# Optimization experiments

Measured on AMD Instinct MI355X. Metric: run time of the kernel, lower is better.

## Reference

```python
import jax, jax.numpy as jnp
from jax import lax
import numpy as np

D_MODEL = 2048
BATCH = 4
SEQ = 4096
DEPTH = 4

PLE_DIM = 256
D_FF = 4 * D_MODEL
EPS = 1e-6
NEG = -1e30
FORCE_BONUS = 1e6

LRU_WIDTH = D_MODEL // 2
LRU_HEADS = 16
LRU_HEAD_DIM = LRU_WIDTH // LRU_HEADS
CONV_WIDTH = 4
LRU_C = 8.0
POOL_WIDTH = D_MODEL // 2
POOL_WINDOWS = (2, 4, 8, 16)
POOL_GROUPS = len(POOL_WINDOWS)
POOL_GROUP_DIM = POOL_WIDTH // POOL_GROUPS
AB_IN = 2 * LRU_WIDTH + POOL_WIDTH
AB_MIX = LRU_WIDTH + POOL_WIDTH

N_HEADS = 16
HEAD_DIM = D_MODEL // N_HEADS
N_KV = 4
HPG = N_HEADS // N_KV
KV_WIDTH = N_KV * HEAD_DIM
CMP_LEN = 32
CMP_STRIDE = 16
CMP_HIDDEN = 512
SEL_LEN = 64
SEL_TOPN = 16
WINDOW = 512
N_BRANCH = 3
Q_BLOCK = 32
C_MIX = N_HEADS * HEAD_DIM
C_IN = C_MIX + 6 * KV_WIDTH + N_BRANCH * N_HEADS

N_EVEN = (DEPTH + 1) // 2
N_ODD = DEPTH // 2


def rmsnorm(x, g):
    xf = x.astype(jnp.float32)
    y = xf * lax.rsqrt(jnp.mean(xf * xf, axis=-1, keepdims=True) + EPS)
    return (y * g.astype(jnp.float32)).astype(x.dtype)


def alibi_slopes():
    h = jnp.arange(1, N_HEADS + 1, dtype=jnp.float32)
    return jnp.exp2(-8.0 * h / N_HEADS).reshape(N_KV, HPG)


def causal_conv(x, w, b):
    S = x.shape[1]
    xp = jnp.pad(x, ((0, 0), (CONV_WIDTH - 1, 0), (0, 0)))
    out = b
    for k in range(CONV_WIDTH):
        out = out + xp[:, k:k + S] * w[k]
    return out


def _lin_combine(c1, c2):
    a1, b1 = c1
    a2, b2 = c2
    return a1 * a2, a2 * b1 + b2


def rg_lru(x, w_r, b_r, w_i, b_i, lam):
    B, S, W = x.shape
    xf = x.astype(jnp.float32)
    xh = xf.reshape(B, S, LRU_HEADS, LRU_HEAD_DIM)
    r = jax.nn.sigmoid(jnp.einsum('bshi,hij->bshj', xh, w_r.astype(jnp.float32)).reshape(B, S, W) + b_r.astype(jnp.float32))
    i = jax.nn.sigmoid(jnp.einsum('bshi,hij->bshj', xh, w_i.astype(jnp.float32)).reshape(B, S, W) + b_i.astype(jnp.float32))
    log_a = -LRU_C * r * jax.nn.softplus(-lam.astype(jnp.float32))
    a = jnp.exp(log_a)
    bvals = jnp.sqrt(-jnp.expm1(2.0 * log_a)) * (i * xf)
    _, h = lax.associative_scan(_lin_combine, (a, bvals), axis=1)
    return h.astype(x.dtype)


def pool_mixer(u, w, scale):
    B, S, _ = u.shape
    ug = u.astype(jnp.float32).reshape(B, S, POOL_GROUPS, POOL_GROUP_DIM)
    cs = jnp.cumsum(ug, axis=1)
    t = jnp.arange(S)
    outs = []
    for g, win in enumerate(POOL_WINDOWS):
        c = cs[:, :, g]
        prev = jnp.pad(c, ((0, 0), (win, 0), (0, 0)))[:, :S]
        cnt = jnp.minimum(t + 1, win).astype(jnp.float32)[None, :, None]
        outs.append((c - prev) / cnt - ug[:, :, g])
    d = jnp.stack(outs, axis=2)
    y = jnp.einsum('bsgi,gij->bsgj', d, w.astype(jnp.float32)).reshape(B, S, POOL_WIDTH)
    return (y * scale.astype(jnp.float32)).astype(u.dtype)


def ab_mixer(hn, w_in, conv_w, conv_b, w_r, b_r, w_i, b_i, lam, pool_w, pool_scale, w_out):
    z = hn @ w_in
    xr, gate, u = jnp.split(z, [LRU_WIDTH, 2 * LRU_WIDTH], axis=-1)
    xr = causal_conv(xr, conv_w, conv_b)
    y_lru = rg_lru(xr, w_r, b_r, w_i, b_i, lam) * jax.nn.gelu(gate)
    y_pool = pool_mixer(u, pool_w, pool_scale)
    return jnp.concatenate([y_lru, y_pool], axis=-1) @ w_out


def compress(kv, pos, w1, w2):
    S = kv.shape[1]
    n_cmp = (S - CMP_LEN) // CMP_STRIDE + 1
    idx = jnp.arange(n_cmp)[:, None] * CMP_STRIDE + jnp.arange(CMP_LEN)[None, :]
    blocks = kv[:, idx] + pos[None, None, :, None, :]
    hid = jax.nn.gelu(jnp.einsum('bnlgd,ldf->bngf', blocks, w1))
    return jnp.einsum('bngf,fd->bngd', hid, w2)


def nsa_mixer(hn, w_in, pos_k, w1_k, w2_k, pos_v, w1_v, w2_v, w_out):
    B, S, _ = hn.shape
    z = hn @ w_in
    splits = np.cumsum([C_MIX] + [KV_WIDTH] * 6).tolist()
    q, kc, vc, ks, vs, kw, vw, gl = jnp.split(z, splits, axis=-1)
    q = q.reshape(B, S, N_KV, HPG, HEAD_DIM) * (HEAD_DIM ** -0.5)
    kv_shape = (B, S, N_KV, HEAD_DIM)
    kc, vc, ks, vs, kw, vw = [a.reshape(kv_shape) for a in (kc, vc, ks, vs, kw, vw)]
    gates = jax.nn.sigmoid(gl.astype(jnp.float32)).reshape(B, S, N_BRANCH, N_KV, HPG)

    k_cmp = compress(kc, pos_k, w1_k, w2_k).astype(jnp.float32)
    v_cmp = compress(vc, pos_v, w1_v, w2_v).astype(jnp.float32)
    n_cmp = k_cmp.shape[1]
    n_sel = S // SEL_LEN
    top_n = min(SEL_TOPN, n_sel)
    cmp_start = jnp.arange(n_cmp) * CMP_STRIDE
    cmp_end = cmp_start + CMP_LEN - 1
    sel_start = jnp.arange(n_sel) * SEL_LEN
    ov = ((cmp_start[:, None] < sel_start[None, :] + SEL_LEN) & (cmp_start[:, None] + CMP_LEN > sel_start[None, :])).astype(jnp.float32)
    ks_blocks = ks.reshape(B, n_sel, SEL_LEN, N_KV, HEAD_DIM).transpose(0, 3, 1, 2, 4)
    vs_blocks = vs.reshape(B, n_sel, SEL_LEN, N_KV, HEAD_DIM).transpose(0, 3, 1, 2, 4)
    kw_pad = jnp.pad(kw, ((0, 0), (WINDOW, 0), (0, 0), (0, 0)))
    vw_pad = jnp.pad(vw, ((0, 0), (WINDOW, 0), (0, 0), (0, 0)))
    slopes = alibi_slopes()
    n_qblk = S // Q_BLOCK
    q_blocks = q.reshape(B, n_qblk, Q_BLOCK, N_KV, HPG, HEAD_DIM).swapaxes(0, 1)
    g_blocks = gates.reshape(B, n_qblk, Q_BLOCK, N_BRANCH, N_KV, HPG).swapaxes(0, 1)
    bi = jnp.arange(B)[:, None, None, None]
    gi = jnp.arange(N_KV)[None, :, None, None]
    jj = jnp.arange(n_sel)

    def one_block(args):
        blk, qb, gb = args
        t0 = blk * Q_BLOCK
        t = t0 + jnp.arange(Q_BLOCK)
        qf = qb.astype(jnp.float32)
        dist_c = (t[:, None] - cmp_end[None, :]).astype(jnp.float32)
        valid_c = dist_c >= 0
        s_c = jnp.einsum('bqghd,bngd->bghqn', qf, k_cmp) - slopes[None, :, :, None, None] * dist_c
        s_c = jnp.where(valid_c, s_c, NEG)
        p_c = jnp.where(valid_c, jax.nn.softmax(s_c, axis=-1), 0.0)
        o_c = jnp.einsum('bghqn,bngd->bqghd', p_c, v_cmp)
        imp = jnp.einsum('bghqn,nm->bgqm', p_c, ov)
        cur = t // SEL_LEN
        forced = (jj[None, :] == 0) | (jj[None, :] == cur[:, None]) | (jj[None, :] == cur[:, None] - 1)
        causal_s = sel_start[None, :] <= t[:, None]
        imp = jnp.where(forced, imp + FORCE_BONUS, imp)
        imp = jnp.where(causal_s, imp, NEG)
        _, idx = lax.top_k(imp, top_n)
        k_g = ks_blocks[bi, gi, idx].astype(jnp.float32)
        v_g = vs_blocks[bi, gi, idx].astype(jnp.float32)
        pos = idx[..., None] * SEL_LEN + jnp.arange(SEL_LEN)
        dist_s = (t[None, None, :, None, None] - pos).astype(jnp.float32)[:, :, None]
        s_s = jnp.einsum('bqghd,bgqnkd->bghqnk', qf, k_g) - slopes[None, :, :, None, None, None] * dist_s
        s_s = jnp.where(dist_s >= 0, s_s, NEG).reshape(B, N_KV, HPG, Q_BLOCK, top_n * SEL_LEN)
        p_s = jax.nn.softmax(s_s, axis=-1).reshape(B, N_KV, HPG, Q_BLOCK, top_n, SEL_LEN)
        o_s = jnp.einsum('bghqnk,bgqnkd->bqghd', p_s, v_g)
        kwb = lax.dynamic_slice_in_dim(kw_pad, t0, WINDOW + Q_BLOCK, axis=1).astype(jnp.float32)
        vwb = lax.dynamic_slice_in_dim(vw_pad, t0, WINDOW + Q_BLOCK, axis=1).astype(jnp.float32)
        s_pos = t0 - WINDOW + jnp.arange(WINDOW + Q_BLOCK)
        dist_w = t[:, None] - s_pos[None, :]
        valid_w = (dist_w >= 0) & (dist_w < WINDOW) & (s_pos[None, :] >= 0)
        s_w = jnp.einsum('bqghd,bkgd->bghqk', qf, kwb) - slopes[None, :, :, None, None] * dist_w.astype(jnp.float32)
        p_w = jax.nn.softmax(jnp.where(valid_w, s_w, NEG), axis=-1)
        o_w = jnp.einsum('bghqk,bkgd->bqghd', p_w, vwb)
        o = gb[:, :, 0, :, :, None] * o_c + gb[:, :, 1, :, :, None] * o_s + gb[:, :, 2, :, :, None] * o_w
        return o.astype(hn.dtype)

    o = lax.map(one_block, (jnp.arange(n_qblk), q_blocks, g_blocks))
    o = o.swapaxes(0, 1).reshape(B, S, C_MIX)
    return o @ w_out


def setup_inputs(seed: int = 0) -> dict:
    key = jax.random.key(seed)
    keys = iter(jax.random.split(key, 48))

    def nrm(shape, scale):
        return jax.random.normal(next(keys), shape, jnp.float32) * scale

    def gain(shape):
        return 1.0 + nrm(shape, 0.05)

    u = jax.random.uniform(next(keys), (N_EVEN, LRU_WIDTH), jnp.float32, 0.9, 0.999)
    s = u ** (1.0 / LRU_C)
    lam = jnp.log(s) - jnp.log1p(-s)
    return {
        'x': nrm((BATCH, SEQ, D_MODEL), 1.0),
        'p': nrm((DEPTH, BATCH, SEQ, PLE_DIM), 1.0),
        'ln_mix_g': gain((DEPTH, D_MODEL)),
        'ab_w_in': nrm((N_EVEN, D_MODEL, AB_IN), D_MODEL ** -0.5),
        'ab_conv_w': nrm((N_EVEN, CONV_WIDTH, LRU_WIDTH), CONV_WIDTH ** -0.5),
        'ab_conv_b': nrm((N_EVEN, LRU_WIDTH), 0.01),
        'ab_w_rgate': nrm((N_EVEN, LRU_HEADS, LRU_HEAD_DIM, LRU_HEAD_DIM), LRU_HEAD_DIM ** -0.5),
        'ab_b_rgate': nrm((N_EVEN, LRU_WIDTH), 0.1),
        'ab_w_igate': nrm((N_EVEN, LRU_HEADS, LRU_HEAD_DIM, LRU_HEAD_DIM), LRU_HEAD_DIM ** -0.5),
        'ab_b_igate': nrm((N_EVEN, LRU_WIDTH), 0.1),
        'ab_lambda': lam,
        'ab_pool_w': nrm((N_EVEN, POOL_GROUPS, POOL_GROUP_DIM, POOL_GROUP_DIM), POOL_GROUP_DIM ** -0.5),
        'ab_pool_scale': gain((N_EVEN, POOL_WIDTH)),
        'ab_w_out': nrm((N_EVEN, AB_MIX, D_MODEL), AB_MIX ** -0.5),
        'c_w_in': nrm((N_ODD, D_MODEL, C_IN), D_MODEL ** -0.5),
        'c_cmp_pos_k': nrm((N_ODD, CMP_LEN, HEAD_DIM), 0.02),
        'c_cmp_w1_k': nrm((N_ODD, CMP_LEN, HEAD_DIM, CMP_HIDDEN), (CMP_LEN * HEAD_DIM) ** -0.5),
        'c_cmp_w2_k': nrm((N_ODD, CMP_HIDDEN, HEAD_DIM), CMP_HIDDEN ** -0.5),
        'c_cmp_pos_v': nrm((N_ODD, CMP_LEN, HEAD_DIM), 0.02),
        'c_cmp_w1_v': nrm((N_ODD, CMP_LEN, HEAD_DIM, CMP_HIDDEN), (CMP_LEN * HEAD_DIM) ** -0.5),
        'c_cmp_w2_v': nrm((N_ODD, CMP_HIDDEN, HEAD_DIM), CMP_HIDDEN ** -0.5),
        'c_w_out': nrm((N_ODD, C_MIX, D_MODEL), C_MIX ** -0.5),
        'ln_mlp_g': gain((DEPTH, D_MODEL)),
        'mlp_w_up': nrm((DEPTH, D_MODEL, D_FF), D_MODEL ** -0.5),
# ... rest of the reference not shown
```

## Files before the change

kernel.hip:

```cpp
#include <hip/hip_runtime.h>
#include <hip/hip_cooperative_groups.h>
#include <cstdio>
namespace cg = cooperative_groups;

#ifndef REP_ATTN
#define REP_ATTN 1
#endif
#ifndef REP_LRU
#define REP_LRU 1
#endif
#ifndef REP_P0
#define REP_P0 1
#endif
#ifndef REP_UP
#define REP_UP 1
#endif
#ifndef MK_ONE_LAUNCH
#define MK_ONE_LAUNCH 1
#endif

#define LAS __attribute__((address_space(3)))
typedef unsigned short bf16_t;
typedef short bf16x8 __attribute__((ext_vector_type(8)));
typedef float f32x4 __attribute__((ext_vector_type(4)));
// ... 209 lines not shown
template <int ACT  > struct EpiBf16 {
    static constexpr bool PERM = true;
    bf16_t* O; int ldc; const float* bias; const float* rss;
    __device__ __forceinline__ void operator()(const f32x4 (&acc)[2][2][4][2], const Unit& u, int wr, int wc, int fr, int fq) const {
        const int row0 = u.pm * BM + wr * 64 + fr, col0 = u.pn * BM + wc * 32 + 8 * fq;
        f32x4 bv[2][2];
#pragma unroll
        for (int bj = 0; bj < 2; ++bj)
#pragma unroll
            for (int n = 0; n < 2; ++n) bv[bj][n] = (ACT == 2) ? *(const f32x4*)(bias + col0 + bj * HALF + 4 * n) : (f32x4){0.f, 0.f, 0.f, 0.f};
        float rsv[2][4];
#pragma unroll
        for (int ai = 0; ai < 2; ++ai)
#pragma unroll
            for (int m = 0; m < 4; ++m) rsv[ai][m] = rss ? row_rstd(rss, row0 + ai * HALF + m * 16, fq, fq * 16 + fr) : 1.f;
        asm volatile("" ::: "memory");
#pragma unroll
        for (int ai = 0; ai < 2; ++ai)
#pragma unroll
            for (int m = 0; m < 4; ++m) { bf16_t* rowp = O + (size_t)(row0 + ai * HALF + m * 16) * ldc + col0;
                const float rs = rsv[ai][m];
#pragma unroll
                for (int bj = 0; bj < 2; ++bj) { f32x4 v0 = acc[ai][bj][m][0] * rs + bv[bj][0], v1 = acc[ai][bj][m][1] * rs + bv[bj][1];
                    if (ACT == 1) {
#pragma unroll
                        for (int j = 0; j < 4; ++j) { const float a = fmaxf(v0[j], 0.f), b = fmaxf(v1[j], 0.f); v0[j] = a * a; v1[j] = b * b; } }
                    if (ACT == 2) {
#pragma unroll
                        for (int j = 0; j < 4; ++j) { v0[j] = gelu_tanh(v0[j]); v1[j] = gelu_tanh(v1[j]); } }
                    u32x4 w; w.x = pk2(v0[0], v0[1]); w.y = pk2(v0[2], v0[3]); w.z = pk2(v1[0], v1[1]); w.w = pk2(v1[2], v1[3]);
                    *(u32x4*)(rowp + bj * HALF) = w; } }
    }
};
template <int MODE> struct EpiF32 {
    static constexpr bool PERM = false;
    const float* base; float* out; const float* pp; int ldc; bf16_t* hb; float* rss_out; const float* rss_in;
    __device__ __forceinline__ void operator()(const f32x4 (&acc)[2][2][4][2], const Unit& u, int wr, int wc, int fr, int fq) const {
        const int row0 = u.pm * BM + wr * 64 + fr, col0 = u.pn * BM + wc * 32 + 4 * fq; const int lane = fq * 16 + fr;
        float rinv[8];
#pragma unroll
        for (int g = 0; g < 8; ++g) rinv[g] = (MODE == 1) ? row_rstd(rss_in, row0 + (g >> 2) * HALF + (g & 3) * 16, fq, lane) : 1.f;
        f32x4 bc[4], pc[4];
        if (MODE != 2) {
#pragma unroll
            for (int q = 0; q < 4; ++q) { const size_t o2 = (size_t)row0 * ldc + col0 + (q >> 1) * HALF + (q & 1) * 16; bc[q] = *(const f32x4*)(base + o2); if (MODE == 1) pc[q] = *(const f32x4*)(pp + o2); } }
#pragma unroll
        for (int g = 0; g < 8; ++g) { const int ai = g >> 2, m = g & 3; const int row = row0 + ai * HALF + m * 16; const size_t off = (size_t)row * ldc + col0;
            f32x4 av[4];
#pragma unroll
            for (int q = 0; q < 4; ++q) { f32x4 a = acc[ai][q >> 1][m][q & 1];
                if (MODE == 0) a = a + bc[q];
                if (MODE == 1) {
#pragma unroll
                    for (int j = 0; j < 4; ++j) a[j] = bc[q][j] + sigmoidf_(a[j] * rinv[g]) * pc[q][j]; }
                av[q] = a; }
            if (MODE != 2) { asm volatile("" : "+v"(av[0]), "+v"(av[1]), "+v"(av[2]), "+v"(av[3]));
                if (g < 7) { const int rown = row0 + ((g + 1) >> 2) * HALF + ((g + 1) & 3) * 16;
#pragma unroll
                    for (int q = 0; q < 4; ++q) { const size_t o2 = (size_t)rown * ldc + col0 + (q >> 1) * HALF + (q & 1) * 16; bc[q] = *(const f32x4*)(base + o2); if (MODE == 1) pc[q] = *(const f32x4*)(pp + o2); } }
                asm volatile("" ::: "memory"); }
            float ss = 0.f;
#pragma unroll
            for (int q = 0; q < 4; ++q) { const size_t o2 = off + (q >> 1) * HALF + (q & 1) * 16; const f32x4 a = av[q];
                *(f32x4*)(out + o2) = a;
                if (MODE != 2) { ss += (a[0] * a[0] + a[1] * a[1]) + (a[2] * a[2] + a[3] * a[3]); u32x2 w; w.x = pk2(a[0], a[1]); w.y = pk2(a[2], a[3]); *(u32x2*)(hb + o2) = w; } }
            if (MODE != 2) { ss += shx(ss, lane, 16); ss += shx(ss, lane, 32); if (fq == 0) rss_out[(size_t)row * 32 + u.pn * 4 + wc] = ss; }
        }
    }
};
struct EpiNsa {
    static constexpr bool PERM = true;
    bf16_t *Q, *KC, *VC, *KS, *VST, *KW, *VWT; float* GL; const float* rss;
    __device__ __forceinline__ void operator()(const f32x4 (&acc)[2][2][4][2], const Unit& u, int wr, int wc, int fr, int fq) const {
        const int row0 = u.pm * BM + wr * 64 + fr; const int pn = u.pn;
        float rsv[2][4];
#pragma unroll
        for (int ai = 0; ai < 2; ++ai)
#pragma unroll
            for (int m = 0; m < 4; ++m) rsv[ai][m] = row_rstd(rss, row0 + ai * HALF + m * 16, fq, fq * 16 + fr);
        asm volatile("" ::: "memory");
#pragma unroll
        for (int ai = 0; ai < 2; ++ai)
#pragma unroll
            for (int m = 0; m < 4; ++m) { const int row = row0 + ai * HALF + m * 16; const int b = row >> 12, s = row & 4095;
                const float rs = rsv[ai][m];
#pragma unroll
                for (int bj = 0; bj < 2; ++bj) { const f32x4 v0 = acc[ai][bj][m][0] * rs, v1 = acc[ai][bj][m][1] * rs;
                    const int cl = bj * HALF + wc * 32 + 8 * fq;
                    if (pn < 8) { u32x4 w; w.x = pk2(v0[0], v0[1]); w.y = pk2(v0[2], v0[3]); w.z = pk2(v1[0], v1[1]); w.w = pk2(v1[2], v1[3]);
                        *(u32x4*)(Q + (size_t)row * 2048 + pn * 256 + cl) = w; }
                    else { const int k = (pn - 8) >> 1; const int c = ((pn - 8) & 1) * 256 + cl; const int g = c >> 7, d = c & 127;
                        if (k == 3 || k == 5) { bf16_t* dst = (k == 3 ? VST : VWT) + ((size_t)((b * 4 + g) * 128 + d)) * 4096 + s;
#pragma unroll
                            for (int j = 0; j < 4; ++j) { dst[(size_t)j * 4096] = (bf16_t)f2bf(v0[j]); dst[(size_t)(4 + j) * 4096] = (bf16_t)f2bf(v1[j]); } }
                        else { bf16_t* dst = (k == 0 ? KC : k == 1 ? VC : k == 2 ? KS : KW) + ((size_t)((b * 4 + g) * 4096 + s)) * 128 + d;
                            u32x4 w; w.x = pk2(v0[0], v0[1]); w.y = pk2(v0[2], v0[3]); w.z = pk2(v1[0], v1[1]); w.w = pk2(v1[2], v1[3]);
                            *(u32x4*)dst = w; } }
 } }
    }
// ... 36 lines not shown
    }
};

constexpr size_t al256(size_t x) { return (x + 255) & ~(size_t)255; }
constexpr size_t SZ_WIN = (size_t)AB_IN * DM * 2, SZ_SQ = (size_t)DM * DM * 2, SZ_CIN = (size_t)C_INP * DM * 2, SZ_W1 = (size_t)512 * 4096 * 2, SZ_W2 = (size_t)256 * 512 * 2;
constexpr size_t SZ_UP = (size_t)DFF * DM * 2, SZ_WP = (size_t)DM * PLE * 2, SZ_WRI = (size_t)16 * 64 * 64 * 2, SZ_POOLT = (size_t)4 * 256 * 256 * 2, SZ_WU = (size_t)DM * 1024 * 2;
constexpr size_t WS_WIN = 0;
constexpr size_t WS_WOUT = WS_WIN + 2 * SZ_WIN;
constexpr size_t WS_CIN = WS_WOUT + 2 * SZ_SQ;
constexpr size_t WS_COUT = WS_CIN + 2 * SZ_CIN;
constexpr size_t WS_W1K = WS_COUT + 2 * SZ_SQ;
constexpr size_t WS_W1V = WS_W1K + 2 * SZ_W1;
constexpr size_t WS_W2K = WS_W1V + 2 * SZ_W1;
constexpr size_t WS_W2V = WS_W2K + 2 * SZ_W2;
constexpr size_t WS_WUP = WS_W2V + 2 * SZ_W2;
constexpr size_t WS_WDN = WS_WUP + 4 * SZ_UP;
constexpr size_t WS_WG = WS_WDN + 4 * SZ_UP;
constexpr size_t WS_WP = WS_WG + 4 * SZ_SQ;
constexpr size_t WS_WR = WS_WP + 4 * SZ_WP;
constexpr size_t WS_WI = WS_WR + 2 * SZ_WRI;
constexpr size_t WS_POOLT = WS_WI + 2 * SZ_WRI;
constexpr size_t WS_WU = WS_POOLT + 2 * SZ_POOLT;
constexpr size_t WS_PB = WS_WU + 2 * SZ_WU;
constexpr size_t WS_POSB = WS_PB + (size_t)4 * T_TOK * PLE * 2;
constexpr size_t WS_XN = WS_POSB + 8192;
constexpr size_t WS_YB = WS_XN + (size_t)T_TOK * DM * 2;
constexpr size_t WS_Z = WS_YB + (size_t)T_TOK * DM * 2;
constexpr size_t SZ_KV = (size_t)16 * 4096 * 128 * 2;
constexpr size_t Z_Q = 0, Z_KC = (size_t)T_TOK * DM * 2, Z_VC = Z_KC + SZ_KV, Z_KS = Z_VC + SZ_KV, Z_VST = Z_KS + SZ_KV, Z_KW = Z_VST + SZ_KV, Z_VWT = Z_KW + SZ_KV;
constexpr size_t Z_GL = Z_VWT + SZ_KV, Z_HIDK = Z_GL + (size_t)T_TOK * 48 * 4, Z_HIDV = Z_HIDK + (size_t)4096 * 512 * 2, Z_KCMP = Z_HIDV + (size_t)4096 * 512 * 2, Z_VCMPT = Z_KCMP + (size_t)4096 * 128 * 2;
constexpr size_t WS_BAR = WS_Z + (size_t)T_TOK * DFF * 2;
constexpr size_t WS_ROWSS = WS_BAR + XCD_BAR_WORDS * 4 + 256;
constexpr size_t WS_PP = WS_ROWSS + (size_t)13 * T_TOK * 32 * 4;
constexpr size_t WS_POSP = WS_PP + (size_t)T_TOK * DM * 4;
constexpr size_t WS_WGL = WS_POSP + (size_t)4 * 64 * 512 * 4;
constexpr size_t WS_END = WS_WGL + (size_t)2 * 256 * DM * 2;
static_assert(Z_VCMPT + 4096 * 128 * 2 <= (size_t)T_TOK * DFF * 2, "z region");
static_assert(WS_END <= (size_t)1 << 30, "workspace");
constexpr int LDS_BYTES = 147456;

struct Args { const float* in[29]; float* out; unsigned char* ws; int lo, hi, one, pad; };

__device__ __forceinline__ void titem_load(float (&v)[64], const float* W, int N, int ldw, int item, int lane) {
    const int nblk = (N + 63) / 64, kb = item / nblk, nb = item % nblk, k0 = 64 * kb, n0 = 64 * nb;
    const int nn = n0 + lane; const bool ok = nn < N;
    const float* p = W + (size_t)k0 * ldw + nn;
#pragma unroll
    for (int i = 0; i < 64; ++i) v[i] = ok ? p[(size_t)i * ldw] : 0.f;
}
__device__ __forceinline__ void titem_store(const float (&v)[64], int N, bf16_t* WT, int ldt, LAS float* scr, int item, int lane, const float* gk) {
    const int nblk = (N + 63) / 64, kb = item / nblk, nb = item % nblk, k0 = 64 * kb, n0 = 64 * nb;
#pragma unroll
    for (int i = 0; i < 64; ++i) scr[i * 65 + lane] = v[i];
    asm volatile("s_waitcnt lgkmcnt(0)" ::: "memory");
    const int c = lane & 7;
    f32x4 g0 = (f32x4){1.f, 1.f, 1.f, 1.f}, g1 = g0; if (gk) { g0 = *(const f32x4*)(gk + k0 + 8 * c); g1 = *(const f32x4*)(gk + k0 + 8 * c + 4); }
#pragma unroll
    for (int j = 0; j < 8; ++j) { const int n = (lane >> 3) + 8 * j; const LAS float* s = scr + (8 * c) * 65 + n;
        u32x4 o; o.x = pk2(s[0 * 65] * g0[0], s[1 * 65] * g0[1]); o.y = pk2(s[2 * 65] * g0[2], s[3 * 65] * g0[3]); o.z = pk2(s[4 * 65] * g1[0], s[5 * 65] * g1[1]); o.w = pk2(s[6 * 65] * g1[2], s[7 * 65] * g1[3]);
        if (n0 + n < N) *(u32x4*)(WT + (size_t)(n0 + n) * ldt + k0 + 8 * c) = o; }
    asm volatile("s_waitcnt lgkmcnt(0)" ::: "memory");
}
__device__ __forceinline__ void conv_mat(const float* W, int K, int N, int ldw, bf16_t* WT, int ldt, LAS float* scr, int gw, int NGW, int lane, int& rot, const float* gk = nullptr) {
    const int nitems = (K / 64) * ((N + 63) / 64);
    int it = gw - rot; if (it < 0) it += NGW;
    rot = (rot + nitems) % NGW;
    if (it >= nitems) return;
    float va[64], vb[64];
    titem_load(va, W, N, ldw, it, lane);
    for (;;) {
        const int n1 = it + NGW; if (n1 < nitems) titem_load(vb, W, N, ldw, n1, lane);
        titem_store(va, N, WT, ldt, scr, it, lane, gk);
        if (n1 >= nitems) break;
        const int n2 = n1 + NGW; if (n2 < nitems) titem_load(va, W, N, ldw, n2, lane);
        titem_store(vb, N, WT, ldt, scr, n1, lane, gk);
        if (n2 >= nitems) break;
        it = n2;
    }
}
__device__ __forceinline__ void conv_plain(const float* src, int rows, int ncols, int lds_, bf16_t* dst, int ldd, int gt, int NGT, const float* gk = nullptr) {
    const int cpr = ncols / 8; const long total = (long)rows * cpr;
    for (long i = gt; i < total; i += NGT) { const int r = (int)(i / cpr), c = (int)(i % cpr) * 8;
        f32x4 a = *(const f32x4*)(src + (size_t)r * lds_ + c), b = *(const f32x4*)(src + (size_t)r * lds_ + c + 4);
        if (gk) { const float gg = gk[r]; a = a * gg; b = b * gg; }
        u32x4 o; o.x = f2bf(a[0]) | (f2bf(a[1]) << 16); o.y = f2bf(a[2]) | (f2bf(a[3]) << 16); o.z = f2bf(b[0]) | (f2bf(b[1]) << 16); o.w = f2bf(b[2]) | (f2bf(b[3]) << 16);
        *(u32x4*)(dst + (size_t)r * ldd + c) = o; }
}
__device__ __forceinline__ void zero_fill16(unsigned char* p, size_t bytes, int gt, int NGT) {
    const u32x4 z = (u32x4){0u, 0u, 0u, 0u};
    for (size_t i = (size_t)gt * 16; i < bytes; i += (size_t)NGT * 16) *(u32x4*)(p + i) = z;
}

template <bool F32OUT>
__device__ __forceinline__ void rmsnorm_rows(const float* X, const float* g, bf16_t* O, float* OF, int bx, int NGW) {
    asm volatile("" ::: "memory"); const int tid = opaque_tid(), lane = tid & 63; const int gw = opq(bx) * 8 + __builtin_amdgcn_readfirstlane(tid >> 6);
    f32x4 gv[8];
#pragma unroll
    for (int j = 0; j < 8; ++j) gv[j] = *(const f32x4*)(g + (lane + 64 * j) * 4);
    for (int r = gw; r < T_TOK; r += NGW) {
        const float* xr = X + (size_t)r * DM; f32x4 v[8]; float s = 0.f;
#pragma unroll
        for (int j = 0; j < 8; ++j) { v[j] = *(const f32x4*)(xr + (lane + 64 * j) * 4); s += (v[j][0] * v[j][0] + v[j][1] * v[j][1]) + (v[j][2] * v[j][2] + v[j][3] * v[j][3]); }
        const float rstd = rsqrtf(wave_sum(s, lane) * (1.f / DM) + EPSV);
#pragma unroll
        for (int j = 0; j < 8; ++j) { const f32x4 y = v[j] * rstd * gv[j];
            if (F32OUT) *(f32x4*)(OF + (size_t)r * DM + (lane + 64 * j) * 4) = y;
            else { u32x2 w; w.x = pk2(y[0], y[1]); w.y = pk2(y[2], y[3]); *(u32x2*)(O + (size_t)r * DM + (lane + 64 * j) * 4) = w; } }
    }
}

__device__ __forceinline__ void rows_to_bf16_ss(const float* X, bf16_t* O, float* rss, int bx, int NGW) {
    const int tid = opaque_tid(), lane = tid & 63; const int gw = opq(bx) * 8 + __builtin_amdgcn_readfirstlane(tid >> 6);
    for (int r = gw; r < T_TOK; r += NGW) {
        const float* xr = X + (size_t)r * DM; f32x4 v[8]; float s = 0.f;
#pragma unroll
        for (int j = 0; j < 8; ++j) { v[j] = *(const f32x4*)(xr + (lane + 64 * j) * 4); s += (v[j][0] * v[j][0] + v[j][1] * v[j][1]) + (v[j][2] * v[j][2] + v[j][3] * v[j][3]); }
        s = wave_sum(s, lane); if (lane < 32) rss[(size_t)r * 32 + lane] = (lane == 0) ? s : 0.f;
#pragma unroll
        for (int j = 0; j < 8; ++j) { u32x2 w; w.x = pk2(v[j][0], v[j][1]); w.y = pk2(v[j][2], v[j][3]); *(u32x2*)(O + (size_t)r * DM + (lane + 64 * j) * 4) = w; }
    }
}
__device__ __forceinline__ void lru_item(LAS unsigned char* lds, int item, const bf16_t* ZE, const float* conv_w, const float* conv_b,
                                         const bf16_t* WrT, const bf16_t* WiT, const float* b_r, const float* b_i, const float* lam, bf16_t* YB) {
    const int tid = opaque_tid(), w = __builtin_amdgcn_readfirstlane(tid >> 6), lane = tid & 63, fr = lane & 15, fq = lane >> 4;
    const int b = item >> 6, hh = (item >> 2) & 15, qq = item & 3;
    LAS unsigned char* XC = lds;
    LAS float* SEGA = (LAS float*)(lds + 36864);
    LAS float* SEGB = SEGA + 1024;
    LAS float* HIN = SEGB + 1024;
    const int co = tid & 7, tr = tid >> 3;
    float cw[4][8], cb[8];
#pragma unroll
    for (int k = 0; k < 4; ++k)
#pragma unroll
        for (int e = 0; e < 8; ++e) cw[k][e] = conv_w[k * 1024 + hh * 64 + co * 8 + e];
// ... 351 lines not shown
                conv_mat(a.in[11] + ((size_t)j * 4 + gI) * 65536, 256, 256, 256, (bf16_t*)(ws + WS_POOLT + j * SZ_POOLT) + gI * 65536, 256, scr, gw, NGW, lane, rot);
            conv_plain(a.in[3] + (size_t)j * DM * AB_IN + 2048, DM, 1024, AB_IN, (bf16_t*)(ws + WS_WU + j * SZ_WU), 1024, gt, NGT, a.in[2] + (2 * j) * DM);
            zero_fill16(ws + WS_WGL + (size_t)j * 256 * DM * 2 + (size_t)48 * DM * 2, (size_t)208 * DM * 2, gt, NGT);
            zero_fill16(ws + WS_W2K + j * SZ_W2 + (size_t)128 * 512 * 2, (size_t)128 * 512 * 2, gt, NGT);
            zero_fill16(ws + WS_W2V + j * SZ_W2 + (size_t)128 * 512 * 2, (size_t)128 * 512 * 2, gt, NGT);
        }
        conv_plain(a.in[1], 4 * T_TOK, PLE, PLE, (bf16_t*)(ws + WS_PB), PLE, gt, NGT);
        rows_to_bf16_ss(a.in[0], XN, (float*)(ws + WS_ROWSS), bx, NGW);
        for (int it = gw; it < 4 * 8 * 64; it += NGW) { const int q = it >> 9, fc = (it >> 6) & 7, kc = it & 63, j = q >> 1;
            const float* pos = a.in[(q & 1) ? 18 : 15] + (size_t)j * 4096 + kc * 64; const float* w1 = a.in[(q & 1) ? 19 : 16] + (size_t)j * 4096 * 512 + (size_t)kc * 64 * 512 + fc * 64 + lane;
            float acc0 = 0.f, acc1 = 0.f, acc2 = 0.f, acc3 = 0.f;
#pragma unroll 4
            for (int k = 0; k < 64; k += 4) { acc0 += pos[k] * w1[(size_t)k * 512]; acc1 += pos[k + 1] * w1[(size_t)(k + 1) * 512]; acc2 += pos[k + 2] * w1[(size_t)(k + 2) * 512]; acc3 += pos[k + 3] * w1[(size_t)(k + 3) * 512]; }
            ((float*)(ws + WS_POSP))[((size_t)q * 64 + kc) * 512 + fc * 64 + lane] = (acc0 + acc1) + (acc2 + acc3); }
    }
    SEAM();
    if (EN(1) && ON()) {
        if (bx < 64) { const int j = bx >> 5, gI = (bx >> 3) & 3, pn = bx & 7;
            pg8::Gemm gm{(const bf16_t*)(ws + WS_POOLT + j * SZ_POOLT) + gI * 65536, (const bf16_t*)(ws + WS_WU + j * SZ_WU) + gI * 256, 256, 2048, 256, 256, 1024};
            pg8::StaticOrder S; S.init(256, 2048, G, pn);
            EpiBf16<0> E{(bf16_t*)(ws + WS_WIN + j * SZ_WIN) + (size_t)(2048 + gI * 256) * DM, DM, nullptr, nullptr};
            pg8::gemm_phase(lds, gm, S, E); }
        else { const int tid = opaque_tid(); const float* pp = (const float*)(ws + WS_POSP);
            for (int o = (bx - 64) * 512 + tid; o < 2048; o += (G - 64) * 512) { const int q = o >> 9, f = o & 511; float acc = 0.f;
                for (int kc = 0; kc < 64; ++kc) acc += pp[((size_t)q * 64 + kc) * 512 + f];
                posb[o] = acc; } }
    }
    SEAM();
#pragma unroll 1
    for (int layer = 0; layer < 4; ++layer) {
        const int j = layer >> 1; const bool even = (layer & 1) == 0;
        unsigned char* wsl = opqp(ws); unsigned char* Zl = wsl + WS_Z; bf16_t* XNl = (bf16_t*)(wsl + WS_XN); bf16_t* YBl = (bf16_t*)(wsl + WS_YB); float* posbl = (float*)(wsl + WS_POSB);
        const float* hin = (layer == 0) ? a.in[0] : a.out;
        float* RSS = (float*)(wsl + WS_ROWSS); float* PPl = (float*)(wsl + WS_PP);
        const bf16_t* Ain = (layer == 0) ? XNl : YBl;
        if (EN(3) && ON()) {
            if (even) { pg8::Gemm gm{Ain, (const bf16_t*)(wsl + WS_WIN + j * SZ_WIN), T_TOK, AB_IN, DM, DM, DM};
                pg8::StaticOrder S; S.init(T_TOK, AB_IN, opq(G), opq(bx)); EpiBf16<0> E{(bf16_t*)Zl, AB_IN, nullptr, RSS + (size_t)(layer * 3) * T_TOK * 32}; pg8::gemm_phase(lds, gm, S, E); }
            else { pg8::Gemm gm{Ain, (const bf16_t*)(wsl + WS_CIN + j * SZ_CIN), T_TOK, C_INP, DM, DM, DM};
                pg8::StaticOrder S; S.init(T_TOK, C_INP, opq(G), opq(bx));
                EpiNsa E{(bf16_t*)(Zl + Z_Q), (bf16_t*)(Zl + Z_KC), (bf16_t*)(Zl + Z_VC), (bf16_t*)(Zl + Z_KS), (bf16_t*)(Zl + Z_VST), (bf16_t*)(Zl + Z_KW), (bf16_t*)(Zl + Z_VWT), (float*)(Zl + Z_GL), RSS + (size_t)(layer * 3) * T_TOK * 32};
                pg8::gemm_phase(lds, gm, S, E); }
        }
        SEAM();
        if (even) {
            if (EN(4) && ON()) {
#ifndef NO_LRU
#pragma unroll 1
                for (int rp = 0; rp < REP_LRU; ++rp)
                for (int it = opq(bx); it < 256; it += G)
                    lru_item(lds, it, (const bf16_t*)Zl, a.in[4] + (size_t)j * 4096, a.in[5] + j * 1024, (const bf16_t*)(wsl + WS_WR + j * SZ_WRI), (const bf16_t*)(wsl + WS_WI + j * SZ_WRI),
                             a.in[7] + j * 1024, a.in[9] + j * 1024, a.in[10] + j * 1024, YBl);
#endif
                for (int it = opq(bx); it < 256; it += G) pool_item(it, (const bf16_t*)Zl, a.in[12] + j * 1024, YBl);
            }
            SEAM();
        } else {
            if (EN(5) && ON()) {
                if (bx < 64) { const int kv = bx >> 5;
                    pg8::Gemm gm{(const bf16_t*)(Zl + (kv ? Z_VC : Z_KC)), (const bf16_t*)(wsl + (kv ? WS_W1V : WS_W1K) + j * SZ_W1), 4096, 512, 4096, 2048, 4096};
                    pg8::StaticOrder S; S.init(4096, 512, opq(G), opq(bx) & 31);
                    EpiBf16<2> E{(bf16_t*)(Zl + (kv ? Z_HIDV : Z_HIDK)), 512, posbl + (j * 2 + kv) * 512, nullptr}; pg8::gemm_phase(lds, gm, S, E); }
                else if (bx < 128) { pg8::Gemm gm{Ain, (const bf16_t*)(wsl + WS_WGL + (size_t)j * 256 * DM * 2), T_TOK, 256, DM, DM, DM};
                    pg8::StaticOrder S; S.init(T_TOK, 256, opq(G), opq(bx) - 64); EpiGates E{(float*)(Zl + Z_GL), RSS + (size_t)(layer * 3) * T_TOK * 32}; pg8::gemm_phase(lds, gm, S, E); }
                else { pg8::Gemm gp{(const bf16_t*)(wsl + WS_PB) + (size_t)layer * T_TOK * PLE, (const bf16_t*)(wsl + WS_WP + layer * SZ_WP), T_TOK, DM, PLE, PLE, PLE};
                    pg8::StaticOrder S2; S2.init(T_TOK, DM, 128, opq(bx) - 128); EpiF32<2> E2{nullptr, PPl, nullptr, DM, nullptr, nullptr, nullptr}; pg8::gemm_phase(lds, gp, S2, E2); }
            }
            SEAM();
            if (EN(6) && ON()) {
                if (bx < 16) { pg8::Gemm gm{(const bf16_t*)(Zl + Z_HIDK), (const bf16_t*)(wsl + WS_W2K + j * SZ_W2), 4096, 256, 512, 512, 512};
                    pg8::StaticOrder S; S.init(4096, 256, opq(G), opq(bx)); EpiCmp2<0> E{(bf16_t*)(Zl + Z_KCMP)}; pg8::gemm_phase(lds, gm, S, E); }
                else if (bx < 32) { pg8::Gemm gm{(const bf16_t*)(Zl + Z_HIDV), (const bf16_t*)(wsl + WS_W2V + j * SZ_W2), 4096, 256, 512, 512, 512};
                    pg8::StaticOrder S; S.init(4096, 256, opq(G), opq(bx) - 16); EpiCmp2<1> E{(bf16_t*)(Zl + Z_VCMPT)}; pg8::gemm_phase(lds, gm, S, E); }
            }
            SEAM();
            if (EN(7) && ON()) {
#pragma unroll 1
                for (int rp = 0; rp < REP_ATTN; ++rp)
                for (int it = opq(bx), r = 0; it < 1024; it += G, ++r) { const int c = it % 256, rr = it / 256; const int cp = (rr & 1) ? 255 - c : c;
                    const int tq = 63 - (rr * 16 + (cp >> 4)), bgi = cp & 15;
#ifndef NO_ATTN
                    nsa_item(lds, bgi >> 2, bgi & 3, tq, (const bf16_t*)(Zl + Z_Q), (const bf16_t*)(Zl + Z_KS), (const bf16_t*)(Zl + Z_VST), (const bf16_t*)(Zl + Z_KW), (const bf16_t*)(Zl + Z_VWT),
                             (const bf16_t*)(Zl + Z_KCMP), (const bf16_t*)(Zl + Z_VCMPT), (const float*)(Zl + Z_GL), YBl);
#endif
                }
                __syncthreads();
            }
            SEAM();
        }
        if (EN(8) && ON()) { pg8::Gemm gm{YBl, (const bf16_t*)(wsl + (even ? WS_WOUT : WS_COUT) + j * SZ_SQ), T_TOK, DM, DM, DM, DM};
            pg8::StaticOrder S; S.init(T_TOK, DM, opq(G), opq(bx)); EpiF32<0> E{hin, a.out, nullptr, DM, XNl, RSS + (size_t)(layer * 3 + 1) * T_TOK * 32, nullptr}; pg8::gemm_phase(lds, gm, S, E);
            if (even) { pg8::Gemm gp{(const bf16_t*)(wsl + WS_PB) + (size_t)layer * T_TOK * PLE, (const bf16_t*)(wsl + WS_WP + layer * SZ_WP), T_TOK, DM, PLE, PLE, PLE};
              pg8::StaticOrder S2; S2.init(T_TOK, DM, opq(G), opq(bx)); EpiF32<2> E2{nullptr, PPl, nullptr, DM, nullptr, nullptr, nullptr}; pg8::gemm_phase(lds, gp, S2, E2); } }
        SEAM();
        if (EN(10) && ON())
#pragma unroll 1
        for (int rpu = 0; rpu < REP_UP; ++rpu) { pg8::Gemm gm{XNl, (const bf16_t*)(wsl + WS_WUP + layer * SZ_UP), T_TOK, DFF, DM, DM, DM};
            pg8::StaticOrder S; S.init(T_TOK, DFF, opq(G), opq(bx)); EpiBf16<1> E{(bf16_t*)Zl, DFF, nullptr, RSS + (size_t)(layer * 3 + 1) * T_TOK * 32}; pg8::gemm_phase(lds, gm, S, E); }
        SEAM();
        if (EN(11) && ON()) { pg8::Gemm gm{(const bf16_t*)Zl, (const bf16_t*)(wsl + WS_WDN + layer * SZ_UP), T_TOK, DM, DFF, DFF, DFF};
            pg8::StaticOrder S; S.init(T_TOK, DM, opq(G), opq(bx)); EpiF32<0> E{a.out, a.out, nullptr, DM, XNl, RSS + (size_t)(layer * 3 + 2) * T_TOK * 32, nullptr}; pg8::gemm_phase(lds, gm, S, E); }
        SEAM();
        if (EN(13) && ON()) { pg8::Gemm gm{XNl, (const bf16_t*)(wsl + WS_WG + layer * SZ_SQ), T_TOK, DM, DM, DM, DM};
            pg8::StaticOrder S; S.init(T_TOK, DM, opq(G), opq(bx)); EpiF32<1> E{a.out, a.out, PPl, DM, YBl, RSS + (size_t)(layer * 3 + 3) * T_TOK * 32, RSS + (size_t)(layer * 3 + 2) * T_TOK * 32}; pg8::gemm_phase(lds, gm, S, E); }
        SEAM();
    }
    if (EN(14) && ON()) rmsnorm_rows<true>(a.out, a.in[28], nullptr, a.out, bx, NGW);
#undef ON
#undef SEAM
}
constexpr int N_PHASES = 1 + 2 * 9 + 2 * 11 + 1;

extern "C" void kernel_launch(void* const* d_in, const int* in_sizes, int n_in, void* d_out, int out_size, void* d_ws, size_t ws_size, hipStream_t stream) {
    static int grid = 0;
    if (grid == 0) {
        if (n_in != 29 || ws_size < WS_END) { fprintf(stderr, "kernel_launch: unexpected n_in %d / ws %zu (need %zu)\n", n_in, ws_size, (size_t)WS_END); grid = -1; return; }
        int dev = 0, cus = 0, per_cu = 0;
        hipGetDevice(&dev); hipDeviceGetAttribute(&cus, hipDeviceAttributeMultiprocessorCount, dev);
        if (hipFuncSetAttribute((const void*)fwd_kernel, hipFuncAttributeMaxDynamicSharedMemorySize, LDS_BYTES) != hipSuccess) { fprintf(stderr, "hipFuncSetAttribute failed\n"); grid = -1; return; }
        if (hipOccupancyMaxActiveBlocksPerMultiprocessor(&per_cu, (const void*)fwd_kernel, 512, LDS_BYTES) != hipSuccess || per_cu < 1) { fprintf(stderr, "occupancy query: %d\n", per_cu); per_cu = 1; }
        (void)hipGetLastError();
        grid = cus;
    }
    if (grid < 0) return;
    Args a{};
    for (int i = 0; i < 29; ++i) a.in[i] = (const float*)d_in[i];
    a.out = (float*)d_out; a.ws = (unsigned char*)d_ws;
#if MK_ONE_LAUNCH
    (void)hipMemsetAsync((unsigned char*)d_ws + WS_BAR, 0, XCD_BAR_WORDS * 4, stream);
    a.lo = 0; a.hi = 1 << 30; a.one = 1; a.pad = 0;
    void* args[] = {&a};
    hipError_t e = hipLaunchCooperativeKernel((const void*)fwd_kernel, dim3(grid), dim3(512), args, LDS_BYTES, stream);
    if (e != hipSuccess) fprintf(stderr, "cooperative launch failed: %s (grid %d)\n", hipGetErrorString(e), grid);
#else
    for (int p = 0; p < N_PHASES; ++p) { a.lo = p; a.hi = p + 1; a.one = 0; a.pad = 0;
        hipLaunchKernelGGL(fwd_kernel, dim3(grid), dim3(512), LDS_BYTES, stream, a); }
#endif
}
```

Baseline: 8.579 ms.

## Keep residual stream and PLE projection in bf16 with ping-pong buffers

The fp32 residual stream and the fp32 per-layer-embedding projection buffer are replaced with bf16 storage. Two bf16 buffers alternate by layer. The residual GEMM epilogues now read and write bf16 in place and fold in the separate bf16 shadow copy that used to feed the next GEMM. The final RMSNorm reads the bf16 residual. This roughly halves epilogue read and write traffic on the residual adds. The cost is rounding the residual to bf16 after every add, which can build up error across layers.

```diff
diff --git a/kernel.hip b/kernel.hip
--- a/kernel.hip
+++ b/kernel.hip
@@ -265,39 +265,39 @@
                     *(u32x4*)(rowp + bj * HALF) = w; } }
     }
 };
-template <int MODE> struct EpiF32 {
-    static constexpr bool PERM = false;
-    const float* base; float* out; const float* pp; int ldc; bf16_t* hb; float* rss_out; const float* rss_in;
+template <int MODE> struct EpiRes {
+    static constexpr bool PERM = true;
+    const bf16_t* base; bf16_t* out; const bf16_t* pp; int ldc; float* rss_out; const float* rss_in;
     __device__ __forceinline__ void operator()(const f32x4 (&acc)[2][2][4][2], const Unit& u, int wr, int wc, int fr, int fq) const {
-        const int row0 = u.pm * BM + wr * 64 + fr, col0 = u.pn * BM + wc * 32 + 4 * fq; const int lane = fq * 16 + fr;
+        const int row0 = u.pm * BM + wr * 64 + fr, col0 = u.pn * BM + wc * 32 + 8 * fq; const int lane = fq * 16 + fr;
         float rinv[8];
 #pragma unroll
         for (int g = 0; g < 8; ++g) rinv[g] = (MODE == 1) ? row_rstd(rss_in, row0 + (g >> 2) * HALF + (g & 3) * 16, fq, lane) : 1.f;
-        f32x4 bc[4], pc[4];
-        if (MODE != 2) {
-#pragma unroll
-            for (int q = 0; q < 4; ++q) { const size_t o2 = (size_t)row0 * ldc + col0 + (q >> 1) * HALF + (q & 1) * 16; bc[q] = *(const f32x4*)(base + o2); if (MODE == 1) pc[q] = *(const f32x4*)(pp + o2); } }
+        u32x4 bc[2], pc[2];
+#pragma unroll
+        for (int bj = 0; bj < 2; ++bj) { const size_t o2 = (size_t)row0 * ldc + col0 + bj * HALF; bc[bj] = *(const u32x4*)(base + o2); if (MODE == 1) pc[bj] = *(const u32x4*)(pp + o2); }
 #pragma unroll
         for (int g = 0; g < 8; ++g) { const int ai = g >> 2, m = g & 3; const int row = row0 + ai * HALF + m * 16; const size_t off = (size_t)row * ldc + col0;
-            f32x4 av[4];
-#pragma unroll
-            for (int q = 0; q < 4; ++q) { f32x4 a = acc[ai][q >> 1][m][q & 1];
-                if (MODE == 0) a = a + bc[q];
-                if (MODE == 1) {
-#pragma unroll
-                    for (int j = 0; j < 4; ++j) a[j] = bc[q][j] + sigmoidf_(a[j] * rinv[g]) * pc[q][j]; }
-                av[q] = a; }
-            if (MODE != 2) { asm volatile("" : "+v"(av[0]), "+v"(av[1]), "+v"(av[2]), "+v"(av[3]));
-                if (g < 7) { const int rown = row0 + ((g + 1) >> 2) * HALF + ((g + 1) & 3) * 16;
-#pragma unroll
-                    for (int q = 0; q < 4; ++q) { const size_t o2 = (size_t)rown * ldc + col0 + (q >> 1) * HALF + (q & 1) * 16; bc[q] = *(const f32x4*)(base + o2); if (MODE == 1) pc[q] = *(const f32x4*)(pp + o2); } }
-                asm volatile("" ::: "memory"); }
+            f32x4 av[2][2];
+#pragma unroll
+            for (int bj = 0; bj < 2; ++bj) { f32x4 a0 = acc[ai][bj][m][0], a1 = acc[ai][bj][m][1];
+                const f32x4 b0 = (f32x4){bflo(bc[bj].x), bfhi(bc[bj].x), bflo(bc[bj].y), bfhi(bc[bj].y)}, b1 = (f32x4){bflo(bc[bj].z), bfhi(bc[bj].z), bflo(bc[bj].w), bfhi(bc[bj].w)};
+                if (MODE == 0) { a0 = a0 + b0; a1 = a1 + b1; }
+                if (MODE == 1) { const f32x4 p0 = (f32x4){bflo(pc[bj].x), bfhi(pc[bj].x), bflo(pc[bj].y), bfhi(pc[bj].y)}, p1 = (f32x4){bflo(pc[bj].z), bfhi(pc[bj].z), bflo(pc[bj].w), bfhi(pc[bj].w)};
+#pragma unroll
+                    for (int j = 0; j < 4; ++j) { a0[j] = b0[j] + sigmoidf_(a0[j] * rinv[g]) * p0[j]; a1[j] = b1[j] + sigmoidf_(a1[j] * rinv[g]) * p1[j]; } }
+                av[bj][0] = a0; av[bj][1] = a1; }
+            asm volatile("" : "+v"(av[0][0]), "+v"(av[0][1]), "+v"(av[1][0]), "+v"(av[1][1]));
+            if (g < 7) { const int rown = row0 + ((g + 1) >> 2) * HALF + ((g + 1) & 3) * 16;
+#pragma unroll
+                for (int bj = 0; bj < 2; ++bj) { const size_t o2 = (size_t)rown * ldc + col0 + bj * HALF; bc[bj] = *(const u32x4*)(base + o2); if (MODE == 1) pc[bj] = *(const u32x4*)(pp + o2); } }
+            asm volatile("" ::: "memory");
             float ss = 0.f;
 #pragma unroll
-            for (int q = 0; q < 4; ++q) { const size_t o2 = off + (q >> 1) * HALF + (q & 1) * 16; const f32x4 a = av[q];
-                *(f32x4*)(out + o2) = a;
-                if (MODE != 2) { ss += (a[0] * a[0] + a[1] * a[1]) + (a[2] * a[2] + a[3] * a[3]); u32x2 w; w.x = pk2(a[0], a[1]); w.y = pk2(a[2], a[3]); *(u32x2*)(hb + o2) = w; } }
-            if (MODE != 2) { ss += shx(ss, lane, 16); ss += shx(ss, lane, 32); if (fq == 0) rss_out[(size_t)row * 32 + u.pn * 4 + wc] = ss; }
+            for (int bj = 0; bj < 2; ++bj) { const f32x4 a0 = av[bj][0], a1 = av[bj][1];
+                ss += ((a0[0] * a0[0] + a0[1] * a0[1]) + (a0[2] * a0[2] + a0[3] * a0[3])) + ((a1[0] * a1[0] + a1[1] * a1[1]) + (a1[2] * a1[2] + a1[3] * a1[3]));
+                u32x4 w; w.x = pk2(a0[0], a0[1]); w.y = pk2(a0[2], a0[3]); w.z = pk2(a1[0], a1[1]); w.w = pk2(a1[2], a1[3]); *(u32x4*)(out + off + bj * HALF) = w; }
+            ss += shx(ss, lane, 16); ss += shx(ss, lane, 32); if (fq == 0) rss_out[(size_t)row * 32 + u.pn * 4 + wc] = ss;
         }
     }
 };
@@ -400,9 +400,10 @@
 constexpr size_t WS_BAR = WS_Z + (size_t)T_TOK * DFF * 2;
 constexpr size_t WS_ROWSS = WS_BAR + XCD_BAR_WORDS * 4 + 256;
 constexpr size_t WS_PP = WS_ROWSS + (size_t)13 * T_TOK * 32 * 4;
-constexpr size_t WS_POSP = WS_PP + (size_t)T_TOK * DM * 4;
+constexpr size_t WS_POSP = WS_PP + (size_t)T_TOK * DM * 2;
 constexpr size_t WS_WGL = WS_POSP + (size_t)4 * 64 * 512 * 4;
-constexpr size_t WS_END = WS_WGL + (size_t)2 * 256 * DM * 2;
+constexpr size_t WS_H2 = WS_WGL + (size_t)2 * 256 * DM * 2;
+constexpr size_t WS_END = WS_H2 + (size_t)T_TOK * DM * 2;
 static_assert(Z_VCMPT + 4096 * 128 * 2 <= (size_t)T_TOK * DFF * 2, "z region");
 static_assert(WS_END <= (size_t)1 << 30, "workspace");
 constexpr int LDS_BYTES = 147456;
@@ -466,9 +467,9 @@
 #pragma unroll
     for (int j = 0; j < 8; ++j) gv[j] = *(const f32x4*)(g + (lane + 64 * j) * 4);
     for (int r = gw; r < T_TOK; r += NGW) {
-        const float* xr = X + (size_t)r * DM; f32x4 v[8]; float s = 0.f;
-#pragma unroll
-        for (int j = 0; j < 8; ++j) { v[j] = *(const f32x4*)(xr + (lane + 64 * j) * 4); s += (v[j][0] * v[j][0] + v[j][1] * v[j][1]) + (v[j][2] * v[j][2] + v[j][3] * v[j][3]); }
+        const bf16_t* xr = (const bf16_t*)X + (size_t)r * DM; f32x4 v[8]; float s = 0.f;
+#pragma unroll
+        for (int j = 0; j < 8; ++j) { const u32x2 w = *(const u32x2*)(xr + (lane + 64 * j) * 4); v[j] = (f32x4){bflo(w.x), bfhi(w.x), bflo(w.y), bfhi(w.y)}; s += (v[j][0] * v[j][0] + v[j][1] * v[j][1]) + (v[j][2] * v[j][2] + v[j][3] * v[j][3]); }
         const float rstd = rsqrtf(wave_sum(s, lane) * (1.f / DM) + EPSV);
 #pragma unroll
         for (int j = 0; j < 8; ++j) { const f32x4 y = v[j] * rstd * gv[j];
@@ -886,8 +887,10 @@
         const int j = layer >> 1; const bool even = (layer & 1) == 0;
         unsigned char* wsl = opqp(ws); unsigned char* Zl = wsl + WS_Z; bf16_t* XNl = (bf16_t*)(wsl + WS_XN); bf16_t* YBl = (bf16_t*)(wsl + WS_YB); float* posbl = (float*)(wsl + WS_POSB);
         const float* hin = (layer == 0) ? a.in[0] : a.out;
-        float* RSS = (float*)(wsl + WS_ROWSS); float* PPl = (float*)(wsl + WS_PP);
-        const bf16_t* Ain = (layer == 0) ? XNl : YBl;
+        float* RSS = (float*)(wsl + WS_ROWSS); bf16_t* PPl = (bf16_t*)(wsl + WS_PP);
+        bf16_t* hc = (layer & 1) ? (bf16_t*)(wsl + WS_H2) : XNl;
+        bf16_t* hn = (layer & 1) ? XNl : (bf16_t*)(wsl + WS_H2);
+        const bf16_t* Ain = hc;
         if (EN(3) && ON()) {
             if (even) { pg8::Gemm gm{Ain, (const bf16_t*)(wsl + WS_WIN + j * SZ_WIN), T_TOK, AB_IN, DM, DM, DM};
                 pg8::StaticOrder S; S.init(T_TOK, AB_IN, opq(G), opq(bx)); EpiBf16<0> E{(bf16_t*)Zl, AB_IN, nullptr, RSS + (size_t)(layer * 3) * T_TOK * 32}; pg8::gemm_phase(lds, gm, S, E); }
@@ -918,7 +921,7 @@
                 else if (bx < 128) { pg8::Gemm gm{Ain, (const bf16_t*)(wsl + WS_WGL + (size_t)j * 256 * DM * 2), T_TOK, 256, DM, DM, DM};
                     pg8::StaticOrder S; S.init(T_TOK, 256, opq(G), opq(bx) - 64); EpiGates E{(float*)(Zl + Z_GL), RSS + (size_t)(layer * 3) * T_TOK * 32}; pg8::gemm_phase(lds, gm, S, E); }
                 else { pg8::Gemm gp{(const bf16_t*)(wsl + WS_PB) + (size_t)layer * T_TOK * PLE, (const bf16_t*)(wsl + WS_WP + layer * SZ_WP), T_TOK, DM, PLE, PLE, PLE};
-                    pg8::StaticOrder S2; S2.init(T_TOK, DM, 128, opq(bx) - 128); EpiF32<2> E2{nullptr, PPl, nullptr, DM, nullptr, nullptr, nullptr}; pg8::gemm_phase(lds, gp, S2, E2); }
+                    pg8::StaticOrder S2; S2.init(T_TOK, DM, 128, opq(bx) - 128); EpiBf16<0> E2{PPl, DM, nullptr, nullptr}; pg8::gemm_phase(lds, gp, S2, E2); }
             }
             SEAM();
             if (EN(6) && ON()) {
@@ -943,23 +946,23 @@
             SEAM();
         }
         if (EN(8) && ON()) { pg8::Gemm gm{YBl, (const bf16_t*)(wsl + (even ? WS_WOUT : WS_COUT) + j * SZ_SQ), T_TOK, DM, DM, DM, DM};
-            pg8::StaticOrder S; S.init(T_TOK, DM, opq(G), opq(bx)); EpiF32<0> E{hin, a.out, nullptr, DM, XNl, RSS + (size_t)(layer * 3 + 1) * T_TOK * 32, nullptr}; pg8::gemm_phase(lds, gm, S, E);
+            pg8::StaticOrder S; S.init(T_TOK, DM, opq(G), opq(bx)); EpiRes<0> E{hc, hc, nullptr, DM, RSS + (size_t)(layer * 3 + 1) * T_TOK * 32, nullptr}; pg8::gemm_phase(lds, gm, S, E);
             if (even) { pg8::Gemm gp{(const bf16_t*)(wsl + WS_PB) + (size_t)layer * T_TOK * PLE, (const bf16_t*)(wsl + WS_WP + layer * SZ_WP), T_TOK, DM, PLE, PLE, PLE};
-              pg8::StaticOrder S2; S2.init(T_TOK, DM, opq(G), opq(bx)); EpiF32<2> E2{nullptr, PPl, nullptr, DM, nullptr, nullptr, nullptr}; pg8::gemm_phase(lds, gp, S2, E2); } }
+              pg8::StaticOrder S2; S2.init(T_TOK, DM, opq(G), opq(bx)); EpiBf16<0> E2{PPl, DM, nullptr, nullptr}; pg8::gemm_phase(lds, gp, S2, E2); } }
         SEAM();
         if (EN(10) && ON())
 #pragma unroll 1
-        for (int rpu = 0; rpu < REP_UP; ++rpu) { pg8::Gemm gm{XNl, (const bf16_t*)(wsl + WS_WUP + layer * SZ_UP), T_TOK, DFF, DM, DM, DM};
+        for (int rpu = 0; rpu < REP_UP; ++rpu) { pg8::Gemm gm{hc, (const bf16_t*)(wsl + WS_WUP + layer * SZ_UP), T_TOK, DFF, DM, DM, DM};
             pg8::StaticOrder S; S.init(T_TOK, DFF, opq(G), opq(bx)); EpiBf16<1> E{(bf16_t*)Zl, DFF, nullptr, RSS + (size_t)(layer * 3 + 1) * T_TOK * 32}; pg8::gemm_phase(lds, gm, S, E); }
         SEAM();
         if (EN(11) && ON()) { pg8::Gemm gm{(const bf16_t*)Zl, (const bf16_t*)(wsl + WS_WDN + layer * SZ_UP), T_TOK, DM, DFF, DFF, DFF};
-            pg8::StaticOrder S; S.init(T_TOK, DM, opq(G), opq(bx)); EpiF32<0> E{a.out, a.out, nullptr, DM, XNl, RSS + (size_t)(layer * 3 + 2) * T_TOK * 32, nullptr}; pg8::gemm_phase(lds, gm, S, E); }
+            pg8::StaticOrder S; S.init(T_TOK, DM, opq(G), opq(bx)); EpiRes<0> E{hc, hc, nullptr, DM, RSS + (size_t)(layer * 3 + 2) * T_TOK * 32, nullptr}; pg8::gemm_phase(lds, gm, S, E); }
         SEAM();
-        if (EN(13) && ON()) { pg8::Gemm gm{XNl, (const bf16_t*)(wsl + WS_WG + layer * SZ_SQ), T_TOK, DM, DM, DM, DM};
-            pg8::StaticOrder S; S.init(T_TOK, DM, opq(G), opq(bx)); EpiF32<1> E{a.out, a.out, PPl, DM, YBl, RSS + (size_t)(layer * 3 + 3) * T_TOK * 32, RSS + (size_t)(layer * 3 + 2) * T_TOK * 32}; pg8::gemm_phase(lds, gm, S, E); }
+        if (EN(13) && ON()) { pg8::Gemm gm{hc, (const bf16_t*)(wsl + WS_WG + layer * SZ_SQ), T_TOK, DM, DM, DM, DM};
+            pg8::StaticOrder S; S.init(T_TOK, DM, opq(G), opq(bx)); EpiRes<1> E{hc, hn, PPl, DM, RSS + (size_t)(layer * 3 + 3) * T_TOK * 32, RSS + (size_t)(layer * 3 + 2) * T_TOK * 32}; pg8::gemm_phase(lds, gm, S, E); }
         SEAM();
     }
-    if (EN(14) && ON()) rmsnorm_rows<true>(a.out, a.in[28], nullptr, a.out, bx, NGW);
+    if (EN(14) && ON()) rmsnorm_rows<true>((const float*)XN, a.in[28], nullptr, a.out, bx, NGW);
 #undef ON
 #undef SEAM
 }
```

New measurement: 7.888 ms. -8.0%, faster.
